# Performance work log

Hardware: AMD Instinct MI355X
Metric: run time of the kernel (lower is better)

## Reference

```python
"""Two-layer interleaved hybrid decoder trunk (causal).

Layer 0: sandwich-normed dilated sliding-window attention (LongNet mixture of
dilations, T5 relative bias) + sandwich-normed SwiGLU FFN.
Layer 1: sandwich-normed HGRN2 gated linear recurrence (chunkwise form) +
sandwich-normed SwiGLU FFN.

Inputs: x (BATCH, SEQ, D_MODEL) float32 plus learned parameters.
Output: (BATCH, SEQ, D_MODEL).
"""
import math
import jax, jax.numpy as jnp
from jax import lax

D_MODEL = 4096
BATCH = 2
SEQ = 8192
DEPTH = 2

N_MIXERS = 2
RMS_EPS = 1e-6

DILATED_GROUPS = ((128, 1), (512, 4), (2048, 16))
N_GROUPS = 3
ATTN_HEAD_DIM = 128
ATTN_HEADS_PER_GROUP = 16
ATTN_HEADS = N_GROUPS * ATTN_HEADS_PER_GROUP
ATTN_BLOCK = 128
NEG_INF = -1e30

NUM_BUCKETS = 32
MAX_EXACT = 16
REL_MAX_DISTANCE = 2048

HG_HEAD_DIM = 128
HG_HEADS = D_MODEL // HG_HEAD_DIM
HG_CHUNK = 64

D_FF = -(-8 * D_MODEL // (3 * 256)) * 256


def rms_norm(x, gain):
    xf = x.astype(jnp.float32)
    y = xf * lax.rsqrt(jnp.mean(xf * xf, axis=-1, keepdims=True) + RMS_EPS)
    return (y * gain.astype(jnp.float32)).astype(x.dtype)


def t5_causal_bucket(dist):
    dist = jnp.maximum(dist, 0)
    log_ratio = jnp.log(jnp.maximum(dist, 1).astype(jnp.float32) / MAX_EXACT) / math.log(REL_MAX_DISTANCE / MAX_EXACT)
    large = MAX_EXACT + (log_ratio * (NUM_BUCKETS - MAX_EXACT)).astype(jnp.int32)
    large = jnp.minimum(large, NUM_BUCKETS - 1)
    return jnp.where(dist < MAX_EXACT, dist, large)


def dilated_window_group(q, k, v, rel_bias_g, window, dilation):
    '''One head group: query t attends to t, t-d, t-2d, ... down to t-window.
    q, k, v: (B, S, H, Dh); rel_bias_g: (NUM_BUCKETS, H).
    Returns out (B, S, H, Dh) and log softmax denominator (B, S, H).'''
    B, S, H, Dh = q.shape
    span = window // dilation
    n = S // dilation
    nb = -(-n // ATTN_BLOCK)
    n_pad = nb * ATTN_BLOCK

    def to_blocks(a):
        a = a.reshape(B, n, dilation, H, Dh).transpose(0, 3, 2, 1, 4)
        a = jnp.pad(a, ((0, 0), (0, 0), (0, 0), (0, n_pad - n), (0, 0)))
        return a.reshape(B, H, dilation, nb, ATTN_BLOCK, Dh)

    def with_prev(a):
        prev = jnp.pad(a, ((0, 0), (0, 0), (0, 0), (1, 0), (0, 0), (0, 0)))[:, :, :, :-1]
        return jnp.concatenate([prev, a], axis=-2)

    qb = to_blocks(q)
    kc = with_prev(to_blocks(k))
    vc = with_prev(to_blocks(v))

    qi = jnp.arange(ATTN_BLOCK)[:, None]
    ki = jnp.arange(2 * ATTN_BLOCK)[None, :]
    rel = qi - ki + ATTN_BLOCK
    band = (rel >= 0) & (rel <= span)
    valid = band[None] & ((jnp.arange(nb)[:, None, None] > 0) | (ki[None] >= ATTN_BLOCK))
    bias = rel_bias_g[t5_causal_bucket(rel * dilation)].astype(jnp.float32)
    bias = bias.transpose(2, 0, 1)[None, :, None, None]

    logits = jnp.einsum('bhrnqd,bhrnkd->bhrnqk', qb, kc, preferred_element_type=jnp.float32) * (Dh ** -0.5) + bias
    logits = jnp.where(valid, logits, NEG_INF)
    lse = jax.nn.logsumexp(logits, axis=-1)
    probs = jnp.exp(logits - lse[..., None])
    out = jnp.einsum('bhrnqk,bhrnkd->bhrnqd', probs.astype(v.dtype), vc, preferred_element_type=jnp.float32)
    out = out.reshape(B, H, dilation, n_pad, Dh)[:, :, :, :n].transpose(0, 3, 2, 1, 4).reshape(B, S, H, Dh)
    lse = lse.reshape(B, H, dilation, n_pad)[..., :n].transpose(0, 3, 2, 1).reshape(B, S, H)
    return out, lse


def dilated_attention_mixer(y, w_in, w_out, rel_bias):
    B, S, _ = y.shape
    proj = (y @ w_in).reshape(B, S, N_GROUPS, 3, ATTN_HEADS_PER_GROUP, ATTN_HEAD_DIM)
    outs, lses = [], []
    for g, (window, dilation) in enumerate(DILATED_GROUPS):
        cols = rel_bias[:, g * ATTN_HEADS_PER_GROUP:(g + 1) * ATTN_HEADS_PER_GROUP]
        o, l = dilated_window_group(proj[:, :, g, 0], proj[:, :, g, 1], proj[:, :, g, 2], cols, window, dilation)
        outs.append(o)
        lses.append(l)
    alpha = jax.nn.softmax(jnp.stack(lses), axis=0)
    merged = jnp.sum(alpha[..., None] * jnp.stack(outs), axis=0)
    return merged.reshape(B, S, ATTN_HEADS_PER_GROUP * ATTN_HEAD_DIM).astype(y.dtype) @ w_out


def hgrn2_chunk_recurrence(q, k, v, log_f):
    '''S_t = diag(f_t) S_{t-1} + k_t^T v_t ; o_t = q_t S_t, chunkwise.
    q, k, log_f: (B,H,S,Dk) float32; v: (B,H,S,Dv) float32.'''
    B, H, S, Dk = q.shape
    Dv = v.shape[-1]
    nc = S // HG_CHUNK
    mid = HG_CHUNK // 2

    def chunks(a):
        return a.reshape(B, H, nc, HG_CHUNK, a.shape[-1]).transpose(2, 0, 1, 3, 4)

    causal = jnp.tril(jnp.ones((HG_CHUNK, HG_CHUNK), dtype=bool))

    def step(state, inp):
        qc, kc, vc, gc = inp
        b = jnp.cumsum(gc, axis=-2)
        b_ref = b[..., mid - 1:mid, :]
        b_last = b[..., -1:, :]
        inter = jnp.einsum('bhtd,bhde->bhte', qc * jnp.exp(b), state)
        scores = jnp.einsum('bhtd,bhsd->bhts', qc * jnp.exp(b - b_ref), kc * jnp.exp(b_ref - b))
        intra = jnp.einsum('bhts,bhse->bhte', jnp.where(causal, scores, 0.0), vc)
        new_state = state * jnp.exp(b_last[..., 0, :])[..., None] + jnp.einsum('bhsd,bhse->bhde', kc * jnp.exp(b_last - b), vc)
        return new_state, inter + intra

    state0 = jnp.zeros((B, H, Dk, Dv), jnp.float32)
    _, out = lax.scan(step, state0, (chunks(q), chunks(k), chunks(v), chunks(log_f)))
    return out.transpose(1, 2, 0, 3, 4).reshape(B, H, S, Dv)


def hgrn2_mixer(y, w_in, lower_bound, out_gain, w_out):
    B, S, _ = y.shape
    proj = (y @ w_in).reshape(B, S, 4, HG_HEADS, HG_HEAD_DIM).astype(jnp.float32)
    q_raw, f_raw, i_raw, g_raw = proj[:, :, 0], proj[:, :, 1], proj[:, :, 2], proj[:, :, 3]
    lb = lower_bound.astype(jnp.float32).reshape(HG_HEADS, HG_HEAD_DIM)
    forget = lb + (1.0 - lb) * jax.nn.sigmoid(f_raw)
    log_f = jnp.log(forget)
    key = 1.0 - forget
    q = jax.nn.silu(q_raw) * (HG_HEAD_DIM ** -0.5)
    to_bhsd = lambda a: a.transpose(0, 2, 1, 3)
    o = hgrn2_chunk_recurrence(to_bhsd(q), to_bhsd(key), to_bhsd(i_raw), to_bhsd(log_f))
    o = rms_norm(o, out_gain).transpose(0, 2, 1, 3) * jax.nn.silu(g_raw)
    return o.reshape(B, S, HG_HEADS * HG_HEAD_DIM).astype(y.dtype) @ w_out


def swiglu_ffn(y, w_in, w_out):
    h = y @ w_in
    gate, up = h[..., :D_FF], h[..., D_FF:]
    return (jax.nn.silu(gate) * up) @ w_out


def setup_inputs(seed: int = 0) -> dict:
    key = jax.random.key(seed)
    ks = jax.random.split(key, 11)
    n_attn = (DEPTH + 1) // 2
    n_hg = DEPTH // 2
    attn_in_cols = N_GROUPS * 3 * ATTN_HEADS_PER_GROUP * ATTN_HEAD_DIM
    attn_out_rows = ATTN_HEADS_PER_GROUP * ATTN_HEAD_DIM
    hg_width = HG_HEADS * HG_HEAD_DIM

    def dense(k, shape, fan_in):
        return jax.random.normal(k, shape, jnp.float32) * (fan_in ** -0.5)

    return {
        'x': jax.random.normal(ks[0], (BATCH, SEQ, D_MODEL), jnp.float32),
        'norm_gains': 1.0 + 0.05 * jax.random.normal(ks[1], (DEPTH, 4, D_MODEL), jnp.float32),
        'rel_bias': 0.1 * jax.random.normal(ks[2], (NUM_BUCKETS, ATTN_HEADS), jnp.float32),
        'attn_w_in': dense(ks[3], (n_attn, D_MODEL, attn_in_cols), D_MODEL),
        'attn_w_out': dense(ks[4], (n_attn, attn_out_rows, D_MODEL), attn_out_rows),
        'hgrn_w_in': dense(ks[5], (n_hg, D_MODEL, 4 * hg_width), D_MODEL),
        'hgrn_lb_logits': 1.0 + 0.1 * jax.random.normal(ks[6], (DEPTH, hg_width), jnp.float32),
        'hgrn_out_gain': 1.0 + 0.05 * jax.random.normal(ks[7], (n_hg, HG_HEAD_DIM), jnp.float32),
        'hgrn_w_out': dense(ks[8], (n_hg, hg_width, D_MODEL), hg_width),
        'ffn_w_in': dense(ks[9], (DEPTH, D_MODEL, 2 * D_FF), D_MODEL),
        'ffn_w_out': dense(ks[10], (DEPTH, D_FF, D_MODEL), D_FF),
    }


def reference(x, norm_gains, rel_bias, attn_w_in, attn_w_out, hgrn_w_in, hgrn_lb_logits,
              hgrn_out_gain, hgrn_w_out, ffn_w_in, ffn_w_out):
    lb_probs = jax.nn.softmax(hgrn_lb_logits.astype(jnp.float32), axis=0)
    lower_bounds = jnp.cumsum(lb_probs, axis=0) - lb_probs[0]
    h = x
    for i in range(DEPTH):
        gains = norm_gains[i]
        y = rms_norm(h, gains[0])
        if i % N_MIXERS == 0:
            y = dilated_attention_mixer(y, attn_w_in[i // N_MIXERS], attn_w_out[i // N_MIXERS], rel_bias)
        else:
            y = hgrn2_mixer(y, hgrn_w_in[i // N_MIXERS], lower_bounds[i], hgrn_out_gain[i // N_MIXERS], hgrn_w_out[i // N_MIXERS])
        h = h + rms_norm(y, gains[1])
        y = swiglu_ffn(rms_norm(h, gains[2]), ffn_w_in[i], ffn_w_out[i])
        h = h + rms_norm(y, gains[3])
    return h
```

## Files before the change

kernel.hip:

```cpp
#include <hip/hip_runtime.h>
#include <cstdio>
#include <cstdint>
#ifndef PG8_WGM
#define PG8_WGM 8
#endif
#ifndef MK_FFO_ROT
#define MK_FFO_ROT 1
#endif
namespace pg8 {
#define PG8_LAS __attribute__((address_space(3)))
typedef unsigned short bf16_t;
typedef short bf16x8 __attribute__((ext_vector_type(8)));
typedef float f32x4 __attribute__((ext_vector_type(4)));
typedef unsigned u32x4 __attribute__((ext_vector_type(4)));
constexpr int BM = 256, BK = 64, HALF = 128, HTB = HALF * BK * 2  , STAGE_BYTES = 8 * HTB, NXCD = 8, WGM = PG8_WGM;

__host__ __device__ __forceinline__ int lds_byte(int r, int c) { const int st = (r >> 4) * 2 + (c >> 5), rr = r & 15, cc = c & 31, ob = rr * 64 + cc * 2; return st * 1024 + (ob ^ (((ob >> 9) & 1) << 5)); }
__host__ __device__ __forceinline__ void stage_rc(int b, int& R, int& C) { const int st = b / 1024, sb = b % 1024, swz = sb ^ (((sb >> 9) & 1) << 5); R = (st >> 1) * 16 + swz / 64; C = (st & 1) * 32 + (swz % 64) / 2; }
__host__ __device__ __forceinline__ int perm32(int rho) { const int n = rho >> 4, i = rho & 15; return 8 * (i >> 2) + 4 * n + (i & 3); }

struct Unit { int pm, pn; };
struct Gemm { const bf16_t* A; const bf16_t* Bt; int M, N, K; };

struct StaticOrder {
    int nM, nN, nwg, G, c;
    __host__ __device__ void init(int M, int N, int G_, int c_) { nM = M / BM; nN = N / BM; nwg = nM * nN; G = G_; c = c_; }
    __host__ __device__ bool next(int i, Unit& u) const {
        const long L = (long)i * G + c; if (L >= nwg) return false;
        int wgid = (int)L; { const int q = nwg / NXCD, r = nwg % NXCD, xcd = wgid % NXCD, off = wgid / NXCD; wgid = (xcd < r ? xcd * (q + 1) : r * (q + 1) + (xcd - r) * q) + off; }
        const int nig = WGM * nN, gid = wgid / nig, fm = gid * WGM, gsz = (nM - fm) < WGM ? (nM - fm) : WGM;
        u.pm = fm + ((wgid % nig) % gsz); u.pn = (wgid % nig) / gsz; return true;
    }
    __device__ __forceinline__ void a_ready(const Unit&) const {}
    __device__ __forceinline__ void done(const Unit&) const {}
};

__device__ __forceinline__ unsigned cvt_pk_bf16(float lo, float hi) { unsigned r; asm volatile("v_cvt_pk_bf16_f32 %0, %1, %2" : "=v"(r) : "v"(lo), "v"(hi)); return r; }
typedef float f32x2 __attribute__((ext_vector_type(2)));
typedef int i32x4 __attribute__((ext_vector_type(4)));
template <bool I8> struct AccT { typedef f32x4 type; static __device__ __forceinline__ f32x4 zero() { return (f32x4){0.f, 0.f, 0.f, 0.f}; } };
template <> struct AccT<true> { typedef i32x4 type; static __device__ __forceinline__ i32x4 zero() { return (i32x4){0, 0, 0, 0}; } };
__device__ __forceinline__ f32x4 mma16(bf16x8 a, bf16x8 b, f32x4 c) { return __builtin_amdgcn_mfma_f32_16x16x32_bf16(a, b, c, 0, 0, 0); }
__device__ __forceinline__ i32x4 mma16(bf16x8 a, bf16x8 b, i32x4 c) { return __builtin_amdgcn_mfma_i32_16x16x64_i8(__builtin_bit_cast(i32x4, a), __builtin_bit_cast(i32x4, b), c, 0, 0, 0); }
__host__ __device__ __forceinline__ size_t tm_chunk_off(int r, int cb, int nt, bool perm) {
    const int p = r >> 8, rr = r & 255, half = rr >> 7; int R = rr & 127;
    if (perm) { const int x = R & 31; R = (R & ~31) + 16 * ((x >> 2) & 1) + 4 * (x >> 3) + (x & 3); }
    return ((size_t)(p * nt + (cb >> 7)) * 2 + half) * 16384 + (size_t)lds_byte(R, (cb & 127) >> 1) + (cb & 1);
}
#ifndef MK_ST_SC1
#define MK_ST_SC1 0
#endif
__device__ __forceinline__ void st16(void* p, u32x4 v) {
#if MK_ST_SC1
    asm volatile("global_store_dwordx4 %0, %1, off sc1\n\ts_nop 1" :: "v"(p), "v"(v) : "memory");
#else
    *(u32x4*)p = v;
#endif
}
__device__ __forceinline__ float silu_f(float x) { return x * __builtin_amdgcn_rcpf(1.0f + __expf(-x)); }
template <bool I8> struct EpiBf16T {
    static constexpr bool PERM = true, AFTER_DRAIN = false;
    bf16_t* O; int ldc; int split_cols; size_t split_stride; int dil; const float* sa; const float* sw;
    __device__ __forceinline__ void operator()(const typename AccT<I8>::type (&acc)[2][2][4][2], const Unit& u, int wr, int wc, int fr, int fq) const {
        const int row0 = u.pm * BM + wr * 64 + fr; int colt = u.pn * BM; bf16_t* base = O; int sh = 0;
        if (split_cols) { const int t = colt / split_cols; base += (size_t)t * split_stride; colt -= t * split_cols; if (dil) sh = 2 * (t / 3); }
        const int col0 = colt + wc * 32 + 8 * fq;
        f32x4 swv[2][2];
#pragma unroll
        for (int bj = 0; bj < 2; ++bj)
#pragma unroll
            for (int n = 0; n < 2; ++n) swv[bj][n] = I8 ? *(const f32x4*)(sw + u.pn * BM + wc * 32 + 8 * fq + bj * HALF + 4 * n) : (f32x4){1.f, 1.f, 1.f, 1.f};
#pragma unroll
        for (int ai = 0; ai < 2; ++ai)
#pragma unroll
            for (int m = 0; m < 4; ++m) { int r = row0 + ai * HALF + m * 16; const float sr = I8 ? sa[r] : 1.f;
                if (sh) { const int tt = r & 8191; r = (r & ~8191) + ((tt & ((1 << sh) - 1)) << (13 - sh)) + (tt >> sh); }
                bf16_t* rowp = base + (size_t)r * ldc + col0;
#pragma unroll
                for (int bj = 0; bj < 2; ++bj) { f32x4 v0, v1;
#pragma unroll
                    for (int j = 0; j < 4; ++j) { v0[j] = I8 ? (float)acc[ai][bj][m][0][j] * (sr * swv[bj][0][j]) : (float)acc[ai][bj][m][0][j]; v1[j] = I8 ? (float)acc[ai][bj][m][1][j] * (sr * swv[bj][1][j]) : (float)acc[ai][bj][m][1][j]; }
                    u32x4 w; w.x = cvt_pk_bf16(v0[0], v0[1]); w.y = cvt_pk_bf16(v0[2], v0[3]); w.z = cvt_pk_bf16(v1[0], v1[1]); w.w = cvt_pk_bf16(v1[2], v1[3]);
                    st16(rowp + bj * HALF, w); } }
    }
// ... 195 lines not shown

struct EpiSwiGLU8R {
    static constexpr bool PERM = true, AFTER_DRAIN = false;
    bf16_t* O; int ldc; const float* sa; const float* sw; unsigned* rmax;
    __device__ __forceinline__ void operator()(const i32x4 (&acc)[2][2][4][2], const Unit& u, int wr, int wc, int fr, int fq) const {
        const int row0 = u.pm * BM + wr * 64 + fr, col0 = u.pn * HALF + wc * 32 + 8 * fq, brow0 = u.pn * BM + wc * 32 + 8 * fq;
        f32x4 sg[2], su[2];
#pragma unroll
        for (int n = 0; n < 2; ++n) { sg[n] = *(const f32x4*)(sw + brow0 + 4 * n); su[n] = *(const f32x4*)(sw + brow0 + HALF + 4 * n); }
#pragma unroll
        for (int ai = 0; ai < 2; ++ai)
#pragma unroll
            for (int m = 0; m < 4; ++m) { const int r = row0 + ai * HALF + m * 16; const float sr = sa[r], sru = MK_FFO_ROT ? sr * 0.17677669529663687f : sr; bf16_t* rowp = O + (size_t)r * ldc + col0;
                f32x2 X[4];
#pragma unroll
                for (int n = 0; n < 2; ++n)
#pragma unroll
                    for (int j = 0; j < 4; ++j) { const float gt = (float)acc[ai][0][m][n][j] * (sr * sg[n][j]), up = (float)acc[ai][1][m][n][j] * (sru * su[n][j]); X[2 * n + (j >> 1)][j & 1] = silu_f(gt) * up; }
#if MK_FFO_ROT
#pragma unroll
                for (int k = 0; k < 4; ++k) { const float a = X[k].x, b = X[k].y; X[k] = (f32x2){a + b, a - b}; }
                { f32x2 a = X[0], b = X[1]; X[0] = a + b; X[1] = a - b; a = X[2]; b = X[3]; X[2] = a + b; X[3] = a - b; }
                { f32x2 a = X[0], b = X[2]; X[0] = a + b; X[2] = a - b; a = X[1]; b = X[3]; X[1] = a + b; X[3] = a - b; }
                { float x0 = X[0].x, x1 = X[0].y, x2 = X[1].x, x3 = X[1].y, x4 = X[2].x, x5 = X[2].y, x6 = X[3].x, x7 = X[3].y;
                  asm volatile("v_nop\n\tv_nop\n\tv_permlane16_swap_b32 %0, %4\n\tv_permlane16_swap_b32 %1, %5\n\tv_permlane16_swap_b32 %2, %6\n\tv_permlane16_swap_b32 %3, %7\n\ts_nop 1"
                               : "+v"(x0), "+v"(x1), "+v"(x2), "+v"(x3), "+v"(x4), "+v"(x5), "+v"(x6), "+v"(x7));
                  { const f32x2 a = (f32x2){x0, x1}, b = (f32x2){x4, x5}, c = (f32x2){x2, x3}, d = (f32x2){x6, x7}; X[0] = a + b; X[2] = a - b; X[1] = c + d; X[3] = c - d; }
                  x0 = X[0].x; x1 = X[0].y; x2 = X[1].x; x3 = X[1].y; x4 = X[2].x; x5 = X[2].y; x6 = X[3].x; x7 = X[3].y;
                  asm volatile("v_nop\n\tv_nop\n\tv_permlane32_swap_b32 %0, %2\n\tv_permlane32_swap_b32 %1, %3\n\tv_permlane32_swap_b32 %4, %6\n\tv_permlane32_swap_b32 %5, %7\n\ts_nop 1"
                               : "+v"(x0), "+v"(x1), "+v"(x2), "+v"(x3), "+v"(x4), "+v"(x5), "+v"(x6), "+v"(x7));
                  { const f32x2 a = (f32x2){x0, x1}, b = (f32x2){x2, x3}, c = (f32x2){x4, x5}, d = (f32x2){x6, x7}; X[0] = a + b; X[1] = a - b; X[2] = c + d; X[3] = c - d; } }
#endif
                u32x4 w; w.x = cvt_pk_bf16(X[0].x, X[0].y); w.y = cvt_pk_bf16(X[1].x, X[1].y); w.z = cvt_pk_bf16(X[2].x, X[2].y); w.w = cvt_pk_bf16(X[3].x, X[3].y);
                st16(rowp, w);
                float am = fmaxf(fmaxf(fmaxf(fabsf(X[0].x), fabsf(X[0].y)), fmaxf(fabsf(X[1].x), fabsf(X[1].y))), fmaxf(fmaxf(fabsf(X[2].x), fabsf(X[2].y)), fmaxf(fabsf(X[3].x), fabsf(X[3].y))));
                am = fmaxf(am, __shfl_xor(am, 16)); am = fmaxf(am, __shfl_xor(am, 32));
                if (fq == 0) __hip_atomic_fetch_max(rmax + r, cvt_pk_bf16(am, am) << 16, __ATOMIC_RELAXED, __HIP_MEMORY_SCOPE_AGENT); }
    }
};
template <class Epi, class Sched, bool ALIGN_EPI = false, bool SP2 = false, bool I8 = false, int KREP = 1, int EREP = 1, bool TM = false, int TCH = 0, int LT = 0>
__device__ __forceinline__ void gemm_phase(PG8_LAS unsigned char* lds, const Gemm g, const Sched& S, const Epi& E) {
    const int tid = threadIdx.x, wid = __builtin_amdgcn_readfirstlane(tid >> 6), lane = tid & 63, wr = wid >> 2, wc = wid & 3, fr = lane & 15, fq = lane >> 4;
    const int K = g.K, nt = K / BK;
    unsigned voffA[2], voffB[2];
#pragma unroll
    for (int i = 0; i < 2; ++i) { int R, C; stage_rc(tid * 16 + i * 8192, R, C); const int Rb = Epi::PERM ? ((R & ~31) + perm32(R & 31)) : R;
        voffA[i] = TM ? (unsigned)(tid * 16 + i * 8192) : (unsigned)(R * K + C) * 2u; voffB[i] = TM ? (unsigned)(tid * 16 + i * 8192) : (unsigned)(Rb * K + C) * 2u; }
    const size_t kstep = TM ? (size_t)32768 : (size_t)(BK * 2);
    const size_t hstep = TM ? (size_t)16384 : (size_t)HALF * K * 2;
    const size_t tstep = TM ? (size_t)nt * 32768 : 2 * hstep;
    const unsigned ldsw = (unsigned)wid * 1024u;
    const int aoff = lds_byte(wr * 64 + fr, fq * 8), boff = lds_byte(wc * 32 + fr, fq * 8);
#define PG8_SA(b, h) (((b) * 2 + (h)) * HTB)
#define PG8_SB(b, h) ((4 + (b) * 2 + (h)) * HTB)
#define PG8_STAGE(bufoff, gbase, voff) do { _Pragma("unroll") for (int _i = 0; _i < 2; ++_i) \
        __builtin_amdgcn_global_load_lds((const unsigned*)((const char*)(gbase) + (voff)[_i]), (PG8_LAS unsigned*)(lds + (bufoff) + ldsw + _i * 8192), 16, 0, 0); } while (0)
#define PG8_LDA(dst, b, h) do { _Pragma("unroll") for (int m = 0; m < 4; ++m) _Pragma("unroll") for (int k = 0; k < 2; ++k) dst[m][k] = *(const PG8_LAS bf16x8*)(lds + PG8_SA(b, h) + aoff + m * 2048 + k * 1024); } while (0)
#define PG8_LDB(dst, b, h) do { _Pragma("unroll") for (int n = 0; n < 2; ++n) _Pragma("unroll") for (int k = 0; k < 2; ++k) dst[n][k] = *(const PG8_LAS bf16x8*)(lds + PG8_SB(b, h) + boff + n * 2048 + k * 1024); } while (0)
#ifndef PG8_PRIO
#define PG8_PRIO 1
#endif
#define PG8_MMA(ai, bj, At, Bt) do { if (PG8_PRIO) __builtin_amdgcn_s_setprio(PG8_PRIO); _Pragma("unroll") for (int m = 0; m < 4; ++m) _Pragma("unroll") for (int n = 0; n < 2; ++n) _Pragma("unroll") for (int k = 0; k < 2; ++k) \
        acc[ai][bj][m][n] = mma16(Bt[n][k], At[m][k], acc[ai][bj][m][n]); if (PG8_PRIO) __builtin_amdgcn_s_setprio(0); } while (0)
#define PG8_WAIT_V(n) asm volatile("s_waitcnt vmcnt(" #n ")" ::: "memory")
#define PG8_WAIT_L(n) asm volatile("s_waitcnt lgkmcnt(" #n ")" ::: "memory")
#define PG8_BAR __builtin_amdgcn_s_barrier()
#define PG8_SCHED __builtin_amdgcn_sched_barrier(0)
// ... 176 lines not shown
#endif
constexpr bool TM_FFI = MK_TM_FFI;
#ifndef MK_TCH_FFI
#define MK_TCH_FFI 0
#endif
#ifndef MK_TCH_ALL
#define MK_TCH_ALL 0
#endif
constexpr int TCH_FFI = MK_TCH_FFI, TCH_ALL = MK_TCH_ALL;
#ifndef MK_LT_FFI
#define MK_LT_FFI 0
#endif
constexpr int LT_FFI = MK_LT_FFI;
#ifndef MK_HG_FUSE
#define MK_HG_FUSE 2
#endif
constexpr int HG_FUSE = MK_HG_FUSE;
#ifndef MK_REP_P8
#define MK_REP_P8 1
#endif
constexpr int REP_P8 = MK_REP_P8;
#ifndef MK_FFO_I8
#define MK_FFO_I8 1
#endif
#ifndef MK_FFO_ROT
#define MK_FFO_ROT 1
#endif
constexpr bool FFO_I8 = MK_FFO_I8;
#ifndef MK_REP_BAR
#define MK_REP_BAR 0
#endif
constexpr int REP_BAR = MK_REP_BAR;
#ifndef MK_NT_W
#define MK_NT_W 1
#endif
#if MK_NT_W
#define MK_LD_W(p) __builtin_nontemporal_load(p)
#else
#define MK_LD_W(p) (*(p))
#endif
#ifndef MK_P0_STRIP
#define MK_P0_STRIP 1
#endif
constexpr bool P0_STRIP = MK_P0_STRIP;
#ifndef MK_HGO_I8
#define MK_HGO_I8 1
#endif
constexpr bool HGO_I8 = MK_HGO_I8;
constexpr int NPH = 16;
constexpr int N_LAUNCHES = MK_N_LAUNCHES;
static_assert(N_LAUNCHES == 1 || N_LAUNCHES == NPH, "MK_N_LAUNCHES is 1 or NPH");

constexpr int BATCH = 2, SEQ = 8192, DM = 4096, M = BATCH * SEQ, DFF = 11008, NQKV = 18432, NHG = 16384, DATT = 2048, HD = 128;
constexpr float RMS_EPS = 1e-6f;
constexpr float QSCALE = 0.08838834764831845f;

constexpr size_t MiB = 1u << 20;
constexpr size_t WS_CTL = 0, CTL_ZERO_BYTES = 1 * MiB;
constexpr size_t WS_TAB = 1 * MiB;
constexpr size_t WS_WATTI = 2 * MiB, WS_WATTO = 146 * MiB, WS_WHGI = 162 * MiB, WS_WHGO = 290 * MiB;
constexpr size_t WS_WFFI = 322 * MiB, WFFI_STRIDE = 172 * MiB, WS_WFFO = 666 * MiB, WFFO_STRIDE = 86 * MiB;
constexpr size_t WS_XN = 838 * MiB;
constexpr size_t WS_Y = 966 * MiB;
constexpr size_t WS_ACT = 322 * MiB;
constexpr size_t WS_ACT_OLD = 1222 * MiB;
constexpr size_t WS_QKV = 1566 * MiB;
constexpr size_t WS_MRG = 2142 * MiB;
constexpr size_t WS_OG = 2206 * MiB;
constexpr size_t WS_END = 2334 * MiB;
constexpr size_t WS_SA = WS_TAB + 128 * 1024, WS_SW = WS_TAB + 256 * 1024;
constexpr size_t WS_W8 = 1222 * MiB, W8_STRIDE = 86 * MiB, WS_W8H = 1394 * MiB, WS_END3 = 2529 * MiB;
constexpr size_t WS_SWH = WS_SW + 4 * 2 * 2 * DFF, WS_SWA = WS_SWH + 4 * NHG, WS_W8A = 1458 * MiB;
static_assert(WS_W8A + (size_t)NQKV * DM <= WS_QKV && WS_SWA + 4 * NQKV <= WS_WATTI, "int8 maps");
// ... 331 lines not shown
        if (F.wave == 0) { asm volatile("s_waitcnt vmcnt(0)" ::: "memory");
            if (F.tid == 0) { (void)xb_add(cnt, 1u); unsigned sp = 0; while (xb_ld(cnt) < 3u && ++sp < (1u << 22)) __builtin_amdgcn_s_sleep(1); } }
        __syncthreads();
        am = fmaxf(am, __builtin_bit_cast(float, xb_ld(gmax + n)));
    }
    const float qs = 127.f / am;
    const int col = c0 + n; int R = col;
    if (MODE == 1) { const int c = (col < DFF) ? col : col - DFF; R = 256 * (c >> 7) + (c & 127) + ((col < DFF) ? 0 : 128); }
    if (MODE == 2) { const int s = col >> 12, cc = col & 4095, c64 = cc & 63; R = 256 * (cc >> 6) + 128 * (s >> 1) + 32 * (c64 >> 4) + 8 * ((c64 >> 2) & 3) + 4 * (s & 1) + (c64 & 3); }
#pragma unroll 2
    for (int t = 0; t < 8; ++t) {
        const int c = 4 * (F.wave + NWAVES * t) + kq;
        if (c < 8 * nb) {
            const LAS v2u* s2 = (const LAS v2u*)(st + n * ST_PITCH + 32 * c);
            unsigned w[4];
#pragma unroll
            for (int j = 0; j < 4; ++j) { const v2u u = s2[j];
                w[j] = q8bits(bflo(u.x), qs) | (q8bits(bfhi(u.x), qs) << 8) | (q8bits(bflo(u.y), qs) << 16) | (q8bits(bfhi(u.y), qs) << 24); }
            const int kb = 128 * b0 + 16 * c;
            if (TMW) *(GAS v4u*)(W8 + pg8::tm_chunk_off(R, kb, KL / 128, true)) = (v4u){w[0], w[1], w[2], w[3]};
            else *(GAS v4u*)(W8 + (size_t)R * KL + kb) = (v4u){w[0], w[1], w[2], w[3]};
        }
    }
    if (F.tid < 16 && b0 == 0) sw[R] = am * (ROT ? 0.17677669529663687f / 127.f : 1.f / 127.f);
    __syncthreads();
}
#ifndef MK_P0_DEFER
#define MK_P0_DEFER 0
#endif
constexpr int SX_FO = 3 * (DM / 16), SX_FI = 2 * DFF / 16, SX_HI = NHG / 16, SX_HO = DM / 16, SX_ALL = 2 * SX_FO + 2 * SX_FI + SX_HI + SX_HO;
constexpr int DEF_FI = MK_P0_DEFER ? 640 : 0, DEF_FO = MK_P0_DEFER ? 213 : 0;
static_assert(DEF_FI <= SX_FI && 3 * DEF_FO <= SX_FO, "deferred strip counts");
__device__ __forceinline__ int strip_full_index(int lst, int j) {
    if (lst == 1) return 2 * SX_FO + SX_FI + j;
    if (lst == 2) return SX_FO + j;
    if (j < SX_FO) return j;
    j -= SX_FO; if (j < SX_FO - 3 * DEF_FO) return SX_FO + 3 * DEF_FO + j;
    j -= SX_FO - 3 * DEF_FO; if (j < SX_FI) return 2 * SX_FO + j;
    j -= SX_FI; if (j < SX_FI - DEF_FI) return 2 * SX_FO + SX_FI + DEF_FI + j;
    j -= SX_FI - DEF_FI; return 2 * SX_FO + 2 * SX_FI + j;
}
template <int LST> __device__ __forceinline__ void run_strips(Frame& F, int j0, int jstep) {
    constexpr int CNT = LST == 0 ? SX_ALL - 3 * DEF_FO - DEF_FI : LST == 1 ? DEF_FI : 3 * DEF_FO;
    const int n = F.lane & 15, kq = F.lane >> 4;
    int j = j0, par = 0;
    if (j < 0 || j >= CNT) return;
    const float* p; int N, kind, l, c0, b0, nb, cgl;
    strip_desc(F, strip_full_index(LST, j), p, N, kind, l, c0, b0, nb, cgl);
    const float* src = p + (size_t)kq * N + c0 + n;
    float v[32];
    { const float* q = src + (size_t)(128 * (b0 + F.wave)) * N; const size_t step = (size_t)4 * N;
#pragma unroll
      for (int i = 0; i < 32; ++i) v[i] = MK_LD_W(q + i * step); }
#pragma unroll 1
    while (j < CNT) {
        const int jn = j + jstep;
        const float* pn; int Nn, kindn, ln, c0n, b0n, nbn, cgln;
        strip_desc(F, strip_full_index(LST, jn < CNT ? jn : j), pn, Nn, kindn, ln, c0n, b0n, nbn, cgln);
        const float* srcn = pn + (size_t)kq * Nn + c0n + n;
        const float* nsrc = srcn + (size_t)(128 * (b0n + F.wave)) * Nn;
        if (LST != 1 && kind == 0) p0_strip<DFF, DM, true, false, 0, true, true>(F, v, src, nsrc, Nn, c0, b0, nb, cgl, F.ws + WS_W8O + l * W8O_STRIDE, (float*)(F.ws + WS_SWO) + l * DM, par);
        else if (LST != 2 && kind == 1) p0_strip<DM, 2 * DFF, false, TM_FFI, 1, false, false>(F, v, src, nsrc, Nn, c0, 0, 32, 0, F.ws + WS_W8 + l * W8_STRIDE, (float*)(F.ws + WS_SW) + l * 2 * DFF, par);
        else if (LST == 0 && kind == 2) p0_strip<DM, NHG, false, false, 2, false, false>(F, v, src, nsrc, Nn, c0, 0, 32, 0, F.ws + WS_W8H, (float*)(F.ws + WS_SWH), par);
        else if (LST == 0) p0_strip<DM, DM, true, false, 0, false, false>(F, v, src, nsrc, Nn, c0, 0, 32, 0, F.ws + WS_W8G, (float*)(F.ws + WS_SWG), par);
        j = jn; src = srcn; kind = kindn; l = ln; c0 = c0n; b0 = b0n; nb = nbn; cgl = cgln; par ^= 1;
    }
    asm volatile("s_waitcnt vmcnt(0)" ::: "memory");
    __syncthreads();
}
template <int LST> __device__ __forceinline__ void run_deferred_strips(Frame& F, int units) {
    if ((LST == 1 ? DEF_FI : 3 * DEF_FO) == 0) return;
    const int rem = units % F.G, bx = (int)blockIdx.x;
    asm volatile("s_waitcnt vmcnt(0)" ::: "memory"); __syncthreads();
    run_strips<LST>(F, rem == 0 ? bx : bx - rem, rem == 0 ? F.G : F.G - rem);
}
__device__ __forceinline__ void p0_prologue(Frame& F) {
    LAS float* scr = (LAS float*)(F.lds + RING_OFF + F.wave * 16384);
    const int gw = F.vcu * NWAVES + F.wave, NGW = F.G * NWAVES;
    constexpr int I0 = (DM / 64) * (NQKV / 32), I1 = (DATT / 64) * (DM / 32), I2 = (DM / 64) * (NHG / 32), I3 = (DM / 64) * (DM / 32), I4 = (DM / 64) * (2 * DFF / 32), I6 = (DFF / 64) * (DM / 32);
    constexpr int NITEMS = P0_STRIP ? I0 + I1 : I0 + I1 + I2 + I3 + 2 * I4 + 2 * I6;
    if (P0_STRIP) run_strips<0>(F, F.vcu, F.G);
    for (int it = gw; it < NITEMS; it += NGW) {
        int r = it;
        if (r < I0) { p0_transpose_item(F.w_att_in, DM, NQKV, (bf16*)(F.ws + WS_WATTI), 0, scr, r, F.lane); continue; } r -= I0;
        if (r < I1) { p0_transpose_item(F.w_att_out, DATT, DM, (bf16*)(F.ws + WS_WATTO), 0, scr, r, F.lane); continue; } r -= I1;
        if (r < I2) { p0_transpose_item(F.w_hg_in, DM, NHG, (bf16*)(F.ws + WS_WHGI), HG_FUSE ? 2 : 0, scr, r, F.lane); continue; } r -= I2;
        if (r < I3) { p0_transpose_item(F.w_hg_out, DM, DM, (bf16*)(F.ws + WS_WHGO), 0, scr, r, F.lane); continue; } r -= I3;
        if (r < 2 * I4) { const int l = r / I4; p0_transpose_item(F.w_ff_in + (size_t)l * DM * 2 * DFF, DM, 2 * DFF, (bf16*)(F.ws + WS_WFFI + l * WFFI_STRIDE), 1, scr, r - l * I4, F.lane); continue; } r -= 2 * I4;
        { const int l = r / I6; p0_transpose_item(F.w_ff_out + (size_t)l * DFF * DM, DFF, DM, (bf16*)(F.ws + WS_WFFO + l * WFFO_STRIDE), 0, scr, r - l * I6, F.lane); }
    }
    float* BT = (float*)(F.ws + WS_TAB); float* LB = (float*)(F.ws + WS_TAB + 65536);
    const int gt = blockIdx.x * (NWAVES * 64) + F.tid, NT = F.G * NWAVES * 64;
    for (int idx = gt; idx < 3 * 16 * 129; idx += NT) { const int g = idx / (16 * 129), rem = idx - g * 16 * 129, h = rem / 129, j = rem - h * 129;
        BT[idx] = F.rel_bias[t5_bucket(j << (2 * g)) * 48 + g * 16 + h]; }
    for (int c = gt; c < DM; c += NT) { const float l0 = F.lb_logits[c], l1 = F.lb_logits[DM + c]; LB[c] = 1.f / (1.f + expf(l0 - l1)); }
    norm_rows<false, ATT_I8 ? 2 : 1>(F, F.x, nullptr, nullptr, (bf16*)(F.ws + WS_XN), nullptr, F.gains, (float*)(F.ws + WS_SA));
}
__device__ __forceinline__ void attn_naive(Frame& F) {
    const int gw = F.vcu * NWAVES + F.wave, NGW = F.G * NWAVES;
    const bf16* QKV = (const bf16*)(F.ws + WS_QKV); bf16* MRG = (bf16*)(F.ws + WS_MRG); const float* BT = (const float*)(F.ws + WS_TAB);
    for (int item = gw; item < M * 16; item += NGW) {
        const int m = item >> 4, h = item & 15, t = m & (SEQ - 1);
        float mx = -1e30f, l = 0.f, a0 = 0.f, a1 = 0.f;
#pragma unroll 1
        for (int g = 0; g < 3; ++g) {
            const int sh = 2 * g;
            const unsigned qw = *(const GAS unsigned*)(QKV + (size_t)m * NQKV + g * 6144 + h * 128 + 2 * F.lane);
            const float q0 = bflo(qw) * QSCALE, q1 = bfhi(qw) * QSCALE;
            const int jmax = (t >> sh) < 128 ? (t >> sh) : 128;
            const float* bt = BT + (g * 16 + h) * 129;
#pragma unroll 1
            for (int j0 = 0; j0 <= jmax; j0 += 8) {
                unsigned kw[8], vw[8]; float bs[8];
#pragma unroll
// ... 574 lines not shown
    Frame F;
    F.lds = (LAS unsigned char*)lds;
    F.MISC = (volatile LAS unsigned*)(F.lds + MISC_OFF);
    F.tid = threadIdx.x; F.lane = F.tid & 63; F.wave = __builtin_amdgcn_readfirstlane(F.tid >> 6);
    F.G = gridDim.x; { const int bx = blockIdx.x; F.vcu = (F.G % 8 == 0) ? (bx % 8) * (F.G / 8) + bx / 8 : bx; }
#define GRID_BAR(seam) do { if (N_LAUNCHES != 1) { if (F.tid == 0) __hip_atomic_store(F.ctl + CW_TMO, 0xBADBA0u | (unsigned)(seam), RLX_AGENT); } \
    else { xcd_barrier(bar); } } while (0)
    unsigned char* ws = args.ws; F.ws = ws;
    F.ctl = (gu32*)(ws + WS_CTL);
    F.x = args.in[0]; F.gains = args.in[1]; F.rel_bias = args.in[2]; F.w_att_in = args.in[3]; F.w_att_out = args.in[4]; F.w_hg_in = args.in[5];
    F.lb_logits = args.in[6]; F.hg_gain = args.in[7]; F.w_hg_out = args.in[8]; F.w_ff_in = args.in[9]; F.w_ff_out = args.in[10]; F.out = args.out;
    for (int u = F.tid; u < (LDS_BYTES - LDSCTL_OFF) / 4; u += NWAVES * 64) ((LAS unsigned*)(F.lds + LDSCTL_OFF))[u] = 0u;
    __syncthreads();
    XcdBarrier bar; bar.bar = (unsigned*)(F.ctl + CW_BAR); bar.x = 0; bar.st = nullptr;
    if (N_LAUNCHES == 1) bar = xcd_barrier_post((unsigned*)(F.ctl + CW_BAR), F.MISC + 8);

    const int lo = args.ph_lo, hi = args.ph_hi;
#define IN(k) (lo <= (k) && (k) < hi)
#define BOTH(k) (IN(k) && IN((k) + 1))
    bf16* const XN = (bf16*)(ws + WS_XN); bf16* const HB = (bf16*)(ws + WS_HB); bf16* const Y = (bf16*)(ws + WS_Y); bf16* const ACT = (bf16*)(ws + WS_ACT);

    if (IN(0)) { for (int rep_ = 0; rep_ < REP_P0; ++rep_) p0_prologue(F);
        if (FFN_I8 && !P0_STRIP) { GRID_BAR(18);
            for (int l = 0; l < 2; ++l) p0_quant_rows<TM_FFI>(F, (const bf16*)(ws + WS_WFFI + l * WFFI_STRIDE), ws + WS_W8 + l * W8_STRIDE, (float*)(ws + WS_SW) + l * 2 * DFF, 2 * DFF);
            if (HGO_I8) p0_quant_wout<DM>(F, (const bf16*)(ws + WS_WHGO), ws + WS_W8G, (float*)(ws + WS_SWG));
            if (FFO_I8) for (int l = 0; l < 2; ++l) p0_quant_wout<DFF>(F, (const bf16*)(ws + WS_WFFO + l * WFFO_STRIDE), ws + WS_W8O + l * W8O_STRIDE, (float*)(ws + WS_SWO) + l * DM);
            if (ATT_I8) p0_quant_rows<false>(F, (const bf16*)(ws + WS_WATTI), ws + WS_W8A, (float*)(ws + WS_SWA), NQKV);
            if (HG_I8) p0_quant_rows<false>(F, (const bf16*)(ws + WS_WHGI), ws + WS_W8H, (float*)(ws + WS_SWH), NHG); }
        if (BOTH(0)) GRID_BAR(0); }
    if (IN(1)) {
        pg8::StaticOrder S; S.init(M, NQKV, F.G, (int)blockIdx.x);
        pg8::Gemm g{XN, ATT_I8 ? (const bf16*)(ws + WS_W8A) : (const bf16*)(ws + WS_WATTI), M, NQKV, ATT_I8 ? DM / 2 : DM};
        pg8::EpiBf16T<ATT_I8> E{(bf16*)(ws + WS_QKV), ATTN_MFMA ? 2048 : NQKV, ATTN_MFMA ? 2048 : 0, ATTN_MFMA ? (size_t)M * 2048 : 0, ATTN_MFMA ? 1 : 0, (const float*)(ws + WS_SA), (const float*)(ws + WS_SWA)};
        pg8::gemm_phase<pg8::EpiBf16T<ATT_I8>, pg8::StaticOrder, PG8_ALIGN, PG8_SP2, ATT_I8>(F.lds + RING_OFF, g, S, E); if (REP_GEMM > 1) { pg8::gemm_phase<pg8::EpiBf16T<ATT_I8>, pg8::StaticOrder, PG8_ALIGN, PG8_SP2, ATT_I8>(F.lds + RING_OFF, g, S, E); }
        if (BOTH(1)) GRID_BAR(1);
    }
    if (IN(2)) { if (ATTN_MFMA) { for (int rep_ = 0; rep_ < REP_ATT; ++rep_) { attn_mfma(F); GRID_BAR(16); attn_merge(F); if (rep_ + 1 < REP_ATT) GRID_BAR(17); } } else attn_naive(F); if (BOTH(2)) GRID_BAR(2); }
    if (IN(3)) {
        pg8::Gemm g{(const bf16*)(ws + WS_MRG), (const bf16*)(ws + WS_WATTO), M, DM, DATT}; pg8::StaticOrder S; S.init(M, DM, F.G, (int)blockIdx.x);
        pg8::EpiBf16 E{Y, DM, 0, 0, 0, nullptr, nullptr};
        pg8::gemm_phase<pg8::EpiBf16, pg8::StaticOrder, PG8_ALIGN, PG8_SP2>(F.lds + RING_OFF, g, S, E); if (REP_GEMM > 1) { pg8::gemm_phase<pg8::EpiBf16, pg8::StaticOrder, PG8_ALIGN, PG8_SP2>(F.lds + RING_OFF, g, S, E); }
        if (BOTH(3)) GRID_BAR(3);
    }
    if (IN(4)) { for (int rep_ = 0; rep_ < REP_NORM; ++rep_) norm_rows<true, FFN_I8 ? (TM_FFI ? 3 : 2) : 1, false, true>(F, F.x, Y, HB, XN, F.gains + 1 * DM, F.gains + 2 * DM, (float*)(ws + WS_SA)); if (BOTH(4)) GRID_BAR(4); }
    if (IN(5)) {
        pg8::StaticOrder S; S.init(M, 2 * DFF, F.G, (int)blockIdx.x);
        if (FFN_I8) {
            pg8::Gemm g{XN, (const bf16*)(ws + WS_W8), M, 2 * DFF, DM / 2};
            if (FFO_I8) {
                pg8::EpiSwiGLU8R E{ACT, DFF, (const float*)(ws + WS_SA), (const float*)(ws + WS_SW) + 0, (unsigned*)(ws + WS_RMAX) + 0 * M};
                pg8::gemm_phase<pg8::EpiSwiGLU8R, pg8::StaticOrder, PG8_ALIGN, PG8_SP2, true, 1, 1, TM_FFI>(F.lds + RING_OFF, g, S, E);
                if (P0_STRIP) run_deferred_strips<1>(F, (M / 256) * (2 * DFF / 256));
            } else {
            pg8::EpiSwiGLU8 E{ACT, DFF, (const float*)(ws + WS_SA), (const float*)(ws + WS_SW) + 0, (bf16*)(ws + WS_QKV)};
                pg8::gemm_phase<pg8::EpiSwiGLU8, pg8::StaticOrder, PG8_ALIGN, PG8_SP2, true, KREP_FFI, EREP_FFI, TM_FFI, TCH_FFI, LT_FFI>(F.lds + RING_OFF, g, S, E); if (REP_GEMM > 1 || REP_FFI > 1) { pg8::gemm_phase<pg8::EpiSwiGLU8, pg8::StaticOrder, PG8_ALIGN, PG8_SP2, true, 1, 1, TM_FFI>(F.lds + RING_OFF, g, S, E); }
            }
        } else {
            pg8::Gemm g{XN, (const bf16*)(ws + WS_WFFI), M, 2 * DFF, DM};
            pg8::EpiSwiGLU E{ACT, DFF};
            pg8::gemm_phase<pg8::EpiSwiGLU, pg8::StaticOrder, PG8_ALIGN, PG8_SP2>(F.lds + RING_OFF, g, S, E); if (REP_GEMM > 1) { pg8::gemm_phase<pg8::EpiSwiGLU, pg8::StaticOrder, PG8_ALIGN, PG8_SP2>(F.lds + RING_OFF, g, S, E); }
        }
        if (BOTH(5)) GRID_BAR(5);
    }
    if (IN(6)) {
        pg8::StaticOrder S; S.init(M, DM, F.G, (int)blockIdx.x);
        if (FFO_I8) {
            act_quant_rows(F, ACT, ws + WS_ACT8, (const unsigned*)(ws + WS_RMAX) + 0 * M, (float*)(ws + WS_SA2));
// ... 110 lines not shown
```

Before: 8.805 ms.

## Overlap deferred weight-quantization strips with the QKV GEMM phase

Splits the phase-0 weight strip work into two lists. The FFN-out strips run in the prologue, while the FFN-in, HGRN and gate strips move into phase 1, where they run alongside the QKV projection GEMM. Even-numbered blocks run their strips before the GEMM and odd-numbered blocks run them after, so the weight reads should interleave with GEMM traffic and shorten the prologue. It also turns off nontemporal weight loads by default and adds an optional nontemporal store for the activation epilogue, which is off by default. The risks are contention with the GEMM for bandwidth and LDS, and load imbalance between blocks before the grid barrier.

```diff
diff --git a/kernel.hip b/kernel.hip
--- a/kernel.hip
+++ b/kernel.hip
@@ -47,9 +47,19 @@
     if (perm) { const int x = R & 31; R = (R & ~31) + 16 * ((x >> 2) & 1) + 4 * (x >> 3) + (x & 3); }
     return ((size_t)(p * nt + (cb >> 7)) * 2 + half) * 16384 + (size_t)lds_byte(R, (cb & 127) >> 1) + (cb & 1);
 }
+#ifndef MK_ACT_NT
+#define MK_ACT_NT 0
+#endif
 #ifndef MK_ST_SC1
 #define MK_ST_SC1 0
 #endif
+__device__ __forceinline__ void st16nt(void* p, u32x4 v) {
+#if MK_ACT_NT
+    __builtin_nontemporal_store(v, (u32x4*)p);
+#else
+    *(u32x4*)p = v;
+#endif
+}
 __device__ __forceinline__ void st16(void* p, u32x4 v) {
 #if MK_ST_SC1
     asm volatile("global_store_dwordx4 %0, %1, off sc1\n\ts_nop 1" :: "v"(p), "v"(v) : "memory");
@@ -311,7 +321,7 @@
                   { const f32x2 a = (f32x2){x0, x1}, b = (f32x2){x2, x3}, c = (f32x2){x4, x5}, d = (f32x2){x6, x7}; X[0] = a + b; X[1] = a - b; X[2] = c + d; X[3] = c - d; } }
 #endif
                 u32x4 w; w.x = cvt_pk_bf16(X[0].x, X[0].y); w.y = cvt_pk_bf16(X[1].x, X[1].y); w.z = cvt_pk_bf16(X[2].x, X[2].y); w.w = cvt_pk_bf16(X[3].x, X[3].y);
-                st16(rowp, w);
+                st16nt(rowp, w);
                 float am = fmaxf(fmaxf(fmaxf(fabsf(X[0].x), fabsf(X[0].y)), fmaxf(fabsf(X[1].x), fabsf(X[1].y))), fmaxf(fmaxf(fabsf(X[2].x), fabsf(X[2].y)), fmaxf(fabsf(X[3].x), fabsf(X[3].y))));
                 am = fmaxf(am, __shfl_xor(am, 16)); am = fmaxf(am, __shfl_xor(am, 32));
                 if (fq == 0) __hip_atomic_fetch_max(rmax + r, cvt_pk_bf16(am, am) << 16, __ATOMIC_RELAXED, __HIP_MEMORY_SCOPE_AGENT); }
@@ -554,13 +564,17 @@
 #endif
 constexpr int REP_BAR = MK_REP_BAR;
 #ifndef MK_NT_W
-#define MK_NT_W 1
+#define MK_NT_W 0
 #endif
 #if MK_NT_W
 #define MK_LD_W(p) __builtin_nontemporal_load(p)
 #else
 #define MK_LD_W(p) (*(p))
 #endif
+#ifndef MK_P0_OVL
+#define MK_P0_OVL 1
+#endif
+constexpr bool P0_OVL = MK_P0_OVL;
 #ifndef MK_P0_STRIP
 #define MK_P0_STRIP 1
 #endif
@@ -958,6 +972,8 @@
 constexpr int DEF_FI = MK_P0_DEFER ? 640 : 0, DEF_FO = MK_P0_DEFER ? 213 : 0;
 static_assert(DEF_FI <= SX_FI && 3 * DEF_FO <= SX_FO, "deferred strip counts");
 __device__ __forceinline__ int strip_full_index(int lst, int j) {
+    if (lst == 3) return j;
+    if (lst == 4) return 2 * SX_FO + j;
     if (lst == 1) return 2 * SX_FO + SX_FI + j;
     if (lst == 2) return SX_FO + j;
     if (j < SX_FO) return j;
@@ -967,7 +983,7 @@
     j -= SX_FI - DEF_FI; return 2 * SX_FO + 2 * SX_FI + j;
 }
 template <int LST> __device__ __forceinline__ void run_strips(Frame& F, int j0, int jstep) {
-    constexpr int CNT = LST == 0 ? SX_ALL - 3 * DEF_FO - DEF_FI : LST == 1 ? DEF_FI : 3 * DEF_FO;
+    constexpr int CNT = LST == 0 ? SX_ALL - 3 * DEF_FO - DEF_FI : LST == 1 ? DEF_FI : LST == 2 ? 3 * DEF_FO : LST == 3 ? 2 * SX_FO : SX_ALL - 2 * SX_FO;
     const int n = F.lane & 15, kq = F.lane >> 4;
     int j = j0, par = 0;
     if (j < 0 || j >= CNT) return;
@@ -985,10 +1001,10 @@
         strip_desc(F, strip_full_index(LST, jn < CNT ? jn : j), pn, Nn, kindn, ln, c0n, b0n, nbn, cgln);
         const float* srcn = pn + (size_t)kq * Nn + c0n + n;
         const float* nsrc = srcn + (size_t)(128 * (b0n + F.wave)) * Nn;
-        if (LST != 1 && kind == 0) p0_strip<DFF, DM, true, false, 0, true, true>(F, v, src, nsrc, Nn, c0, b0, nb, cgl, F.ws + WS_W8O + l * W8O_STRIDE, (float*)(F.ws + WS_SWO) + l * DM, par);
-        else if (LST != 2 && kind == 1) p0_strip<DM, 2 * DFF, false, TM_FFI, 1, false, false>(F, v, src, nsrc, Nn, c0, 0, 32, 0, F.ws + WS_W8 + l * W8_STRIDE, (float*)(F.ws + WS_SW) + l * 2 * DFF, par);
-        else if (LST == 0 && kind == 2) p0_strip<DM, NHG, false, false, 2, false, false>(F, v, src, nsrc, Nn, c0, 0, 32, 0, F.ws + WS_W8H, (float*)(F.ws + WS_SWH), par);
-        else if (LST == 0) p0_strip<DM, DM, true, false, 0, false, false>(F, v, src, nsrc, Nn, c0, 0, 32, 0, F.ws + WS_W8G, (float*)(F.ws + WS_SWG), par);
+        if (LST != 1 && LST != 4 && kind == 0) p0_strip<DFF, DM, true, false, 0, true, true>(F, v, src, nsrc, Nn, c0, b0, nb, cgl, F.ws + WS_W8O + l * W8O_STRIDE, (float*)(F.ws + WS_SWO) + l * DM, par);
+        else if (LST != 2 && LST != 3 && kind == 1) p0_strip<DM, 2 * DFF, false, TM_FFI, 1, false, false>(F, v, src, nsrc, Nn, c0, 0, 32, 0, F.ws + WS_W8 + l * W8_STRIDE, (float*)(F.ws + WS_SW) + l * 2 * DFF, par);
+        else if ((LST == 0 || LST == 4) && kind == 2) p0_strip<DM, NHG, false, false, 2, false, false>(F, v, src, nsrc, Nn, c0, 0, 32, 0, F.ws + WS_W8H, (float*)(F.ws + WS_SWH), par);
+        else if (LST == 0 || LST == 4) p0_strip<DM, DM, true, false, 0, false, false>(F, v, src, nsrc, Nn, c0, 0, 32, 0, F.ws + WS_W8G, (float*)(F.ws + WS_SWG), par);
         j = jn; src = srcn; kind = kindn; l = ln; c0 = c0n; b0 = b0n; nb = nbn; cgl = cgln; par ^= 1;
     }
     asm volatile("s_waitcnt vmcnt(0)" ::: "memory");
@@ -1005,7 +1021,7 @@
     const int gw = F.vcu * NWAVES + F.wave, NGW = F.G * NWAVES;
     constexpr int I0 = (DM / 64) * (NQKV / 32), I1 = (DATT / 64) * (DM / 32), I2 = (DM / 64) * (NHG / 32), I3 = (DM / 64) * (DM / 32), I4 = (DM / 64) * (2 * DFF / 32), I6 = (DFF / 64) * (DM / 32);
     constexpr int NITEMS = P0_STRIP ? I0 + I1 : I0 + I1 + I2 + I3 + 2 * I4 + 2 * I6;
-    if (P0_STRIP) run_strips<0>(F, F.vcu, F.G);
+    if (P0_STRIP) { if (P0_OVL) run_strips<3>(F, F.vcu, F.G); else run_strips<0>(F, F.vcu, F.G); }
     for (int it = gw; it < NITEMS; it += NGW) {
         int r = it;
         if (r < I0) { p0_transpose_item(F.w_att_in, DM, NQKV, (bf16*)(F.ws + WS_WATTI), 0, scr, r, F.lane); continue; } r -= I0;
@@ -1646,7 +1662,10 @@
         pg8::StaticOrder S; S.init(M, NQKV, F.G, (int)blockIdx.x);
         pg8::Gemm g{XN, ATT_I8 ? (const bf16*)(ws + WS_W8A) : (const bf16*)(ws + WS_WATTI), M, NQKV, ATT_I8 ? DM / 2 : DM};
         pg8::EpiBf16T<ATT_I8> E{(bf16*)(ws + WS_QKV), ATTN_MFMA ? 2048 : NQKV, ATTN_MFMA ? 2048 : 0, ATTN_MFMA ? (size_t)M * 2048 : 0, ATTN_MFMA ? 1 : 0, (const float*)(ws + WS_SA), (const float*)(ws + WS_SWA)};
+        const bool ovl_first = ((int)blockIdx.x & 1) == 0;
+        if (P0_STRIP && P0_OVL && ovl_first) run_strips<4>(F, F.vcu, F.G);
         pg8::gemm_phase<pg8::EpiBf16T<ATT_I8>, pg8::StaticOrder, PG8_ALIGN, PG8_SP2, ATT_I8>(F.lds + RING_OFF, g, S, E); if (REP_GEMM > 1) { pg8::gemm_phase<pg8::EpiBf16T<ATT_I8>, pg8::StaticOrder, PG8_ALIGN, PG8_SP2, ATT_I8>(F.lds + RING_OFF, g, S, E); }
+        if (P0_STRIP && P0_OVL && !ovl_first) { asm volatile("s_waitcnt vmcnt(0)" ::: "memory"); __syncthreads(); run_strips<4>(F, F.vcu, F.G); }
         if (BOTH(1)) GRID_BAR(1);
     }
     if (IN(2)) { if (ATTN_MFMA) { for (int rep_ = 0; rep_ < REP_ATT; ++rep_) { attn_mfma(F); GRID_BAR(16); attn_merge(F); if (rep_ + 1 < REP_ATT) GRID_BAR(17); } } else attn_naive(F); if (BOTH(2)) GRID_BAR(2); }
```

Measured after the change: 8.741 ms. About the same (-0.7%).
